# Optimization experiments

Hardware: AMD Instinct MI355X
Metric: run time of the kernel (lower is better)

Reference implementation:

```python
import math
import jax, jax.numpy as jnp
from jax import lax

D_MODEL = 1024
BATCH = 8
SEQ = 2048
DEPTH = 2

GRID_W = 64
CTX_LEN = 256
N_MIXERS = 2
N_HYENA = (DEPTH + 1) // 2
N_RGLRU = DEPTH // 2
D_FF = 2816
N_MOD = 9
MACARON = 0.5
NORM_EPS = 1e-6
POS_BASE = 10000.0
HY_WIDTH = D_MODEL
HY_SHORT = 3
HY_EMB = 33
HY_BANDS = (HY_EMB - 1) // 2
HY_FILTER_HIDDEN = 64
HY_FAST_DECAY = 0.3
HY_SLOW_DECAY = 1.5
HY_DECAY_TARGET = 1e-2
RG_WIDTH = D_MODEL
RG_HEADS = 4
RG_BLOCK = RG_WIDTH // RG_HEADS
RG_CONV = 4
RG_C = 8.0


F32 = jnp.float32


def rmsnorm(x, g):
    xf = x.astype(F32)
    y = xf * lax.rsqrt(jnp.mean(xf * xf, axis=-1, keepdims=True) + NORM_EPS)
    return (y * g.astype(F32)).astype(x.dtype)


def modulate(x, shift, scale):
    return x * (1 + scale) + shift


def dwconv(u, w, b):
    K = w.shape[0]
    L = u.shape[1]
    lo = (K - 1) // 2
    hi = K - 1 - lo
    up = jnp.pad(u, ((0, 0), (lo, hi), (0, 0)))
    out = b
    for k in range(K):
        out = out + up[:, k:k + L] * w[k]
    return out


def grid_pos_embed(L):
    rows = L // GRID_W
    row = jnp.repeat(jnp.arange(rows, dtype=F32), GRID_W)
    col = jnp.tile(jnp.arange(GRID_W, dtype=F32), rows)
    quarter = D_MODEL // 4
    omega = POS_BASE ** (-jnp.arange(quarter, dtype=F32) / quarter)
    def emb(p):
        ang = p[:, None] * omega[None]
        return jnp.concatenate([jnp.sin(ang), jnp.cos(ang)], axis=-1)
    return jnp.concatenate([emb(row), emb(col)], axis=-1)


def ffn_sublayer(x, shift, scale, gate, g_pre, g_post, w1, w3, w2):
    h = modulate(rmsnorm(x, g_pre), shift, scale)
    y = (jax.nn.silu(h @ w1) * (h @ w3)) @ w2
    return x + MACARON * gate * rmsnorm(y, g_post)


def hyena_filters(L, fw0, fb0, fw1, fb1, fw2, fb2, freq, fwout):
    t = jnp.linspace(0.0, 1.0, L, dtype=F32)[:, None]
    w = 2.0 * math.pi * jnp.arange(L, dtype=F32)[:, None] / L
    f = jnp.linspace(1e-4, HY_BANDS - 1, HY_BANDS, dtype=F32)[None]
    phase = f * w
    z = jnp.concatenate([t, jnp.cos(phase), -jnp.sin(phase)], axis=-1)
    hdn = jnp.sin(freq[0] * (z @ fw0 + fb0))
    hdn = jnp.sin(freq[1] * (hdn @ fw1 + fb1))
    hdn = jnp.sin(freq[2] * (hdn @ fw2 + fb2))
    filt = (hdn @ fwout).astype(F32)
    max_decay = math.log(HY_DECAY_TARGET) / HY_FAST_DECAY
    min_decay = math.log(HY_DECAY_TARGET) / HY_SLOW_DECAY
    deltas = jnp.abs(jnp.linspace(min_decay, max_decay, HY_WIDTH, dtype=F32))
    decay = jnp.exp(-t * deltas[None])
    return filt[:, :HY_WIDTH] * decay, filt[:, HY_WIDTH:] * decay


def bidir_long_conv(u, h_fwd, h_bwd, bias):
    L = u.shape[1]
    filt_circ = jnp.concatenate([h_fwd, jnp.zeros_like(h_fwd[:1]), h_bwd[:0:-1]], axis=0)
    k_f = jnp.fft.rfft(filt_circ, n=2 * L, axis=0)
    uf = u.astype(F32)
    u_f = jnp.fft.rfft(uf, n=2 * L, axis=1)
    y = jnp.fft.irfft(u_f * k_f[None], n=2 * L, axis=1)[:, :L]
    return (y + uf * bias.astype(F32)).astype(u.dtype)


def hyena_mixer(h, w_in, b_in, conv_w, conv_b, fw0, fb0, fw1, fb1, fw2, fb2, freq, fwout,
                filt_bias, w_out, b_out):
    L = h.shape[1]
    u = dwconv(h @ w_in + b_in, conv_w, conv_b)
    x0, x1, v = jnp.split(u, 3, axis=-1)
    h_fwd, h_bwd = hyena_filters(L, fw0, fb0, fw1, fb1, fw2, fb2, freq, fwout)
    y = x0 * bidir_long_conv(x1 * v, h_fwd, h_bwd, filt_bias)
    return y @ w_out + b_out


def rglru_coeffs(xc, wa, ba, wi, bi, lam):
    B, L, R = xc.shape
    xh = xc.reshape(B, L, RG_HEADS, RG_BLOCK)
    r = jax.nn.sigmoid((jnp.einsum('blhi,hij->blhj', xh, wa).reshape(B, L, R) + ba).astype(F32))
    i = jax.nn.sigmoid((jnp.einsum('blhi,hij->blhj', xh, wi).reshape(B, L, R) + bi).astype(F32))
    log_a = -RG_C * r * jax.nn.softplus(-lam.astype(F32))
    a = jnp.exp(log_a)
    b = jnp.sqrt(-jnp.expm1(2.0 * log_a)) * i * xc.astype(F32)
    return a, b


def linear_scan(a, b, h0, reverse):
    if h0 is not None:
        first = -1 if reverse else 0
        b = b.at[:, first].add(a[:, first] * h0)
    def combine(left, right):
        a_l, b_l = left
        a_r, b_r = right
        return a_r * a_l, a_r * b_l + b_r
    _, hs = lax.associative_scan(combine, (a, b), axis=1, reverse=reverse)
    return hs


def rglru_mixer(h_c, h_l, ctx_out, w_in, b_in, conv_w, conv_b, wa, ba, wi, bi, lam, w_out, b_out):
    def project(h):
        u = h @ w_in + b_in
        gate_br, rec_br = jnp.split(u, 2, axis=-1)
        return gate_br, dwconv(rec_br, conv_w, conv_b)
    g_c, xc_c = project(h_c)
    g_l, xc_l = project(h_l)
    y_l = 0.0
    y_c = 0.0
    for d, rev in enumerate((False, True)):
        a_c, b_c = rglru_coeffs(xc_c, wa[d], ba[d], wi[d], bi[d], lam[d])
        hs_c = linear_scan(a_c, b_c, None, rev)
        h_end = hs_c[:, 0] if rev else hs_c[:, -1]
        a_l, b_l = rglru_coeffs(xc_l, wa[d], ba[d], wi[d], bi[d], lam[d])
        y_l = y_l + linear_scan(a_l, b_l, h_end, rev)
        if ctx_out:
            y_c = y_c + hs_c
    out_l = ((y_l * jax.nn.gelu(g_l)) @ w_out + b_out).astype(h_l.dtype)
    out_c = ((y_c * jax.nn.gelu(g_c)) @ w_out + b_out).astype(h_c.dtype) if ctx_out else None
    return out_l, out_c


def setup_inputs(seed: int = 0) -> dict:
    key = jax.random.key(seed)
    ks = iter(jax.random.split(key, 64))
    def nrm(shape, scale):
        return jax.random.normal(next(ks), shape, F32) * scale
    D, F, R = D_MODEL, D_FF, RG_WIDTH
    H3 = 3 * HY_WIDTH
    FO = HY_FILTER_HIDDEN
    a_init = jax.random.uniform(next(ks), (N_RGLRU, 2, R), F32, 0.9, 0.999) ** (1.0 / RG_C)
    return {
        "x": nrm((BATCH, SEQ, D), 1.0),
        "c": nrm((BATCH, D), 1.0),
        "ctx": nrm((BATCH, CTX_LEN, D), 1.0),
        "c_ctx": nrm((D,), 1.0),
        "ada_w": nrm((DEPTH, D, N_MOD * D), D ** -0.5),
        "ada_b": nrm((DEPTH, N_MOD * D), 0.01),
        "norm_g": 1.0 + nrm((DEPTH, 6, D), 0.05),
        "ffn_w1": nrm((DEPTH, 2, D, F), D ** -0.5),
        "ffn_w3": nrm((DEPTH, 2, D, F), D ** -0.5),
        "ffn_w2": nrm((DEPTH, 2, F, D), F ** -0.5),
        "hy_w_in": nrm((N_HYENA, D, H3), D ** -0.5),
        "hy_b_in": nrm((N_HYENA, H3), 0.01),
        "hy_conv_w": nrm((N_HYENA, HY_SHORT, H3), HY_SHORT ** -0.5),
        "hy_conv_b": nrm((N_HYENA, H3), 0.01),
        "hy_fw0": nrm((N_HYENA, HY_EMB, FO), HY_EMB ** -0.5),
        "hy_fb0": nrm((N_HYENA, FO), 0.1),
        "hy_fw1": nrm((N_HYENA, FO, FO), FO ** -0.5),
        "hy_fb1": nrm((N_HYENA, FO), 0.1),
        "hy_fw2": nrm((N_HYENA, FO, FO), FO ** -0.5),
        "hy_fb2": nrm((N_HYENA, FO), 0.1),
        "hy_freq": 1.0 + nrm((N_HYENA, 3, FO), 0.05),
        "hy_fwout": nrm((N_HYENA, FO, 2 * HY_WIDTH), FO ** -0.5),
        "hy_filt_bias": nrm((N_HYENA, HY_WIDTH), 1.0),
        "hy_w_out": nrm((N_HYENA, HY_WIDTH, D), HY_WIDTH ** -0.5),
        "hy_b_out": nrm((N_HYENA, D), 0.01),
        "rg_w_in": nrm((N_RGLRU, D, 2 * R), D ** -0.5),
        "rg_b_in": nrm((N_RGLRU, 2 * R), 0.01),
        "rg_conv_w": nrm((N_RGLRU, RG_CONV, R), RG_CONV ** -0.5),
        "rg_conv_b": nrm((N_RGLRU, R), 0.01),
        "rg_wa": nrm((N_RGLRU, 2, RG_HEADS, RG_BLOCK, RG_BLOCK), RG_BLOCK ** -0.5),
        "rg_ba": nrm((N_RGLRU, 2, R), 0.01),
        "rg_wi": nrm((N_RGLRU, 2, RG_HEADS, RG_BLOCK, RG_BLOCK), RG_BLOCK ** -0.5),
        "rg_bi": nrm((N_RGLRU, 2, R), 0.01),
        "rg_lam": jnp.log(a_init) - jnp.log1p(-a_init),
        "rg_w_out": nrm((N_RGLRU, R, D), R ** -0.5),
        "rg_b_out": nrm((N_RGLRU, D), 0.01),
    }


def reference(x, c, ctx, c_ctx, ada_w, ada_b, norm_g, ffn_w1, ffn_w3, ffn_w2,
              hy_w_in, hy_b_in, hy_conv_w, hy_conv_b, hy_fw0, hy_fb0, hy_fw1, hy_fb1,
              hy_fw2, hy_fb2, hy_freq, hy_fwout, hy_filt_bias, hy_w_out, hy_b_out,
              rg_w_in, rg_b_in, rg_conv_w, rg_conv_b, rg_wa, rg_ba, rg_wi, rg_bi, rg_lam,
              rg_w_out, rg_b_out):
    L = x.shape[1]
    x = x + grid_pos_embed(L).astype(x.dtype)[None]
    s = ctx
    for i in range(DEPTH):
        kind = i % N_MIXERS
        j = i // N_MIXERS
        last = i == DEPTH - 1
        ctx_out = not last
        ctx_in = ctx_out or kind == 1
        g = norm_g[i]
        mod_l = jnp.split((jax.nn.silu(c) @ ada_w[i] + ada_b[i])[:, None, :], N_MOD, axis=-1)
        x = ffn_sublayer(x, mod_l[0], mod_l[1], mod_l[2], g[0], g[1],
                         ffn_w1[i, 0], ffn_w3[i, 0], ffn_w2[i, 0])
        if ctx_in:
            mod_c = jnp.split(jax.nn.silu(c_ctx) @ ada_w[i] + ada_b[i], N_MOD, axis=-1)
            s = ffn_sublayer(s, mod_c[0], mod_c[1], mod_c[2], g[0], g[1],
                             ffn_w1[i, 0], ffn_w3[i, 0], ffn_w2[i, 0])
            h_c = modulate(rmsnorm(s, g[2]), mod_c[3], mod_c[4])
        h_l = modulate(rmsnorm(x, g[2]), mod_l[3], mod_l[4])
        if kind == 0:
            hp = (hy_w_in[j], hy_b_in[j], hy_conv_w[j], hy_conv_b[j], hy_fw0[j], hy_fb0[j],
                  hy_fw1[j], hy_fb1[j], hy_fw2[j], hy_fb2[j], hy_freq[j], hy_fwout[j],
                  hy_filt_bias[j], hy_w_out[j], hy_b_out[j])
            y_l = hyena_mixer(h_l, *hp)
            y_c = hyena_mixer(h_c, *hp) if ctx_out else None
        else:
            y_l, y_c = rglru_mixer(h_c, h_l, ctx_out, rg_w_in[j], rg_b_in[j], rg_conv_w[j],
                                   rg_conv_b[j], rg_wa[j], rg_ba[j], rg_wi[j], rg_bi[j],
                                   rg_lam[j], rg_w_out[j], rg_b_out[j])
        x = x + mod_l[5] * rmsnorm(y_l, g[3])
        x = ffn_sublayer(x, mod_l[6], mod_l[7], mod_l[8], g[4], g[5],
                         ffn_w1[i, 1], ffn_w3[i, 1], ffn_w2[i, 1])
        if ctx_out:
            s = s + mod_c[5] * rmsnorm(y_c, g[3])
            s = ffn_sublayer(s, mod_c[6], mod_c[7], mod_c[8], g[4], g[5],
                             ffn_w1[i, 1], ffn_w3[i, 1], ffn_w2[i, 1])
    return x
```

## Files before the change

kernel.hip:

```cpp
#include <hip/hip_runtime.h>
#include <hip/hip_cooperative_groups.h>
#include <cstdio>
#include <cstdint>
namespace cg = cooperative_groups;

#define LAS __attribute__((address_space(3)))
typedef unsigned short bf16_t;
typedef short bf16x8 __attribute__((ext_vector_type(8)));
typedef float f32x4 __attribute__((ext_vector_type(4)));
typedef float f32x2 __attribute__((ext_vector_type(2)));
typedef unsigned u32x4 __attribute__((ext_vector_type(4)));
typedef unsigned u32x2 __attribute__((ext_vector_type(2)));

constexpr int T_ALL = 18432, T_LAT = 16384, DM = 1024, FF = 2816, SEQ = 2048, CTXL = 256, NB = 8;
constexpr int LDS_MAIN = 131072;
constexpr int LDS_BYTES = LDS_MAIN + 16;
constexpr int NPHASE = 26;
#define REPEAT_MASK 0u
constexpr size_t OFF_XS = 0;
constexpr size_t OFF_Y = OFF_XS + 8388608;
constexpr size_t OFF_H = OFF_Y + 37748736;
constexpr size_t OFF_BIG = OFF_H + 37748736;
constexpr size_t OFF_W = OFF_BIG + 113246208;
constexpr size_t OFF_MOD = OFF_W + 42991616;
constexpr size_t OFF_EXTRA = OFF_MOD + 663552;
constexpr size_t OFF_SP8 = OFF_EXTRA + 75497472;
constexpr size_t OFF_BAR = OFF_SP8 + 8192;
constexpr size_t WS_END = OFF_BAR + 16384;
constexpr size_t W_13_0 = 0, W_2_0 = 5767168, W_13_1 = 8650752, W_2_1 = 14417920, W_MIX = 17301504;
constexpr size_t W_HYIN = W_MIX, W_HYOUT = W_MIX + 3145728;
constexpr size_t W_RGIN = W_MIX, W_GATE = W_MIX + 2097152, W_RGOUT = W_MIX + 3145728;
constexpr size_t OFF_FILT = OFF_EXTRA;
constexpr size_t OFF_FILTC = OFF_EXTRA + 8388608;
constexpr size_t OFF_YP = OFF_EXTRA + 16777216;

#define PARG const __attribute__((address_space(4))) Params&
struct Params { const float* in[36]; float* out; unsigned char* ws; int ph_lo, ph_hi; };

__device__ __forceinline__ float bf2f(unsigned v) { return __uint_as_float(v << 16); }
__device__ __forceinline__ unsigned f2bf(float f) { unsigned u = __float_as_uint(f); u += 0x7FFFu + ((u >> 16) & 1u); return u >> 16; }
__device__ __forceinline__ unsigned pack2(float lo, float hi) { return f2bf(lo) | (f2bf(hi) << 16); }
__device__ __forceinline__ unsigned cvt_pk_bf16(float lo, float hi) { unsigned r; asm volatile("v_cvt_pk_bf16_f32 %0, %1, %2" : "=v"(r) : "v"(lo), "v"(hi)); return r; }
__device__ __forceinline__ float sigmoidf_(float x) { return 1.0f / (1.0f + __expf(-x)); }
__device__ __forceinline__ float siluf_(float x) { return x / (1.0f + __expf(-x)); }
__device__ __forceinline__ float geluf_(float x) { const float u = 0.7978845608f * (x + 0.044715f * x * x * x); const float e = __expf(2.0f * u); const float t = 1.0f - 2.0f / (e + 1.0f); return 0.5f * x * (1.0f + t); }
__device__ __forceinline__ float wave_sum(float v) {
#pragma unroll
    for (int o = 32; o > 0; o >>= 1) v += __shfl_xor(v, o, 64);
    return v;
}

namespace pg8 {
constexpr int BM = 256, BK = 64, HALF = 128, HTB = HALF * BK * 2, NXCD = 8, WGM = 8;
__host__ __device__ __forceinline__ int lds_byte(int r, int c) { const int st = (r >> 4) * 2 + (c >> 5), rr = r & 15, cc = c & 31, ob = rr * 64 + cc * 2; return st * 1024 + (ob ^ (((ob >> 9) & 1) << 5)); }
__host__ __device__ __forceinline__ void stage_rc(int b, int& R, int& C) { const int st = b / 1024, sb = b % 1024, swz = sb ^ (((sb >> 9) & 1) << 5); R = (st >> 1) * 16 + swz / 64; C = (st & 1) * 32 + (swz % 64) / 2; }
__host__ __device__ __forceinline__ int perm32(int rho) { const int n = rho >> 4, i = rho & 15; return 8 * (i >> 2) + 4 * n + (i & 3); }
struct Unit { int pm, pn, ks, nt, koff; };
struct Gemm { const bf16_t* A; const bf16_t* Bt; int M, N, K, lda, ldb, agrp, agoff; };
struct StaticOrder {
    int nM, nN, nwg, G, c, nctx, KS, ntt;
    __device__ void init(int M_main, int N, int K, int G_, int c_, int ctx_panels, int ks_) { nM = M_main / BM; nN = N / BM; nwg = nM * nN; G = G_; c = c_; nctx = ctx_panels; KS = ks_; ntt = K / BK; }
    __device__ bool next(int i, Unit& u) const {
        const long L = (long)i * G + c;
        if (L >= nwg) {
            int e = (int)(L - nwg); if (e >= nctx * nN * KS) return false;
            u.ks = e % KS; e /= KS; u.pn = e % nN; u.pm = 64 + e / nN; u.nt = ntt / KS; u.koff = u.ks * u.nt * BK; return true;
        }
        int wgid = (int)L; { const int q = nwg / NXCD, r = nwg % NXCD, xcd = wgid % NXCD, off = wgid / NXCD; wgid = (xcd < r ? xcd * (q + 1) : r * (q + 1) + (xcd - r) * q) + off; }
        const int nig = WGM * nN, gid = wgid / nig, fm = gid * WGM, gsz = (nM - fm) < WGM ? (nM - fm) : WGM;
        u.pm = fm + ((wgid % nig) % gsz); u.pn = (wgid % nig) / gsz; u.ks = 0; u.nt = ntt; u.koff = 0; return true;
    }
};

template <class Epi>
__device__ __forceinline__ void gemm_phase(LAS unsigned char* lds, const Gemm g, const StaticOrder& S, const Epi& E) {
    const int tid = threadIdx.x, wid = __builtin_amdgcn_readfirstlane(tid >> 6), lane = tid & 63, wr = wid >> 2, wc = wid & 3, fr = lane & 15, fq = lane >> 4;
    unsigned voffA[2], voffB[2];
#pragma unroll
    for (int i = 0; i < 2; ++i) { int R, C; stage_rc(tid * 16 + i * 8192, R, C); const int Rb = Epi::PERM ? ((R & ~31) + perm32(R & 31)) : R;
        voffA[i] = (unsigned)(R * g.lda + C) * 2u; voffB[i] = (unsigned)(Rb * g.ldb + C) * 2u; }
    const size_t kstep = (size_t)(BK * 2);
    const size_t hstepA = (size_t)HALF * g.lda * 2, hstepB = (size_t)HALF * g.ldb * 2;
    const size_t tstepA = 2 * hstepA, tstepB = 2 * hstepB;
    const unsigned ldsw = (unsigned)wid * 1024u;
    const int aoff = lds_byte(wr * 64 + fr, fq * 8), boff = lds_byte(wc * 32 + fr, fq * 8);
#define PG8_SA(b, h) (((b) * 2 + (h)) * HTB)
#define PG8_SB(b, h) ((4 + (b) * 2 + (h)) * HTB)
#define PG8_STAGE(bufoff, gbase, voff) do { _Pragma("unroll") for (int _i = 0; _i < 2; ++_i) \
        __builtin_amdgcn_global_load_lds((const unsigned*)((const char*)(gbase) + (voff)[_i]), (LAS unsigned*)(lds + (bufoff) + ldsw + _i * 8192), 16, 0, 0); } while (0)
#define PG8_LDA(dst, b, h) do { _Pragma("unroll") for (int m = 0; m < 4; ++m) _Pragma("unroll") for (int k = 0; k < 2; ++k) dst[m][k] = *(const LAS bf16x8*)(lds + PG8_SA(b, h) + aoff + m * 2048 + k * 1024); } while (0)
#define PG8_LDB(dst, b, h) do { _Pragma("unroll") for (int n = 0; n < 2; ++n) _Pragma("unroll") for (int k = 0; k < 2; ++k) dst[n][k] = *(const LAS bf16x8*)(lds + PG8_SB(b, h) + boff + n * 2048 + k * 1024); } while (0)
#define PG8_MMA(ai, bj, At, Bt) do { __builtin_amdgcn_s_setprio(1); _Pragma("unroll") for (int m = 0; m < 4; ++m) _Pragma("unroll") for (int n = 0; n < 2; ++n) _Pragma("unroll") for (int k = 0; k < 2; ++k) \
        acc[ai][bj][m][n] = __builtin_amdgcn_mfma_f32_16x16x32_bf16(Bt[n][k], At[m][k], acc[ai][bj][m][n], 0, 0, 0); __builtin_amdgcn_s_setprio(0); } while (0)
#define PG8_WAIT_V(n) asm volatile("s_waitcnt vmcnt(" #n ")" ::: "memory")
#define PG8_WAIT_L(n) asm volatile("s_waitcnt lgkmcnt(" #n ")" ::: "memory")
#define PG8_BAR __builtin_amdgcn_s_barrier()
#define PG8_SCHED __builtin_amdgcn_sched_barrier(0)
#define PG8_UA(u) ((const char*)g.A + (size_t)(u).pm * tstepA + (size_t)((u).pn / g.agrp) * (size_t)g.agoff * 2 + (size_t)(u).koff * 2)
// ... 112 lines not shown
                const int row = row0 + ai * HALF + m * 16;
                const float rb = rbias ? rbias[row] : 0.f;
                bf16_t* rowp = base + (size_t)row * ldc + col0;
#pragma unroll
                for (int bj = 0; bj < 2; ++bj) { f32x4 v0 = acc[ai][bj][m][0] + bv[bj][0] + rb, v1 = acc[ai][bj][m][1] + bv[bj][1] + rb;
                    u32x4 w; w.x = cvt_pk_bf16(v0[0], v0[1]); w.y = cvt_pk_bf16(v0[2], v0[3]); w.z = cvt_pk_bf16(v1[0], v1[1]); w.w = cvt_pk_bf16(v1[2], v1[3]);
                    *(u32x4*)(rowp + bj * HALF) = w; }
            }
    }
};
__device__ __forceinline__ float dpp_shr(float oldv, float v, int sh) {
    int r;
    switch (sh) {
    case 1: r = __builtin_amdgcn_update_dpp(__float_as_int(oldv), __float_as_int(v), 0x111, 0xf, 0xf, false); break;
    case 2: r = __builtin_amdgcn_update_dpp(__float_as_int(oldv), __float_as_int(v), 0x112, 0xf, 0xf, false); break;
    case 4: r = __builtin_amdgcn_update_dpp(__float_as_int(oldv), __float_as_int(v), 0x114, 0xf, 0xf, false); break;
    default: r = __builtin_amdgcn_update_dpp(__float_as_int(oldv), __float_as_int(v), 0x118, 0xf, 0xf, false); break;
    }
    return __int_as_float(r);
}
__device__ __forceinline__ float dpp_shl(float oldv, float v, int sh) {
    int r;
    switch (sh) {
    case 1: r = __builtin_amdgcn_update_dpp(__float_as_int(oldv), __float_as_int(v), 0x101, 0xf, 0xf, false); break;
    case 2: r = __builtin_amdgcn_update_dpp(__float_as_int(oldv), __float_as_int(v), 0x102, 0xf, 0xf, false); break;
    case 4: r = __builtin_amdgcn_update_dpp(__float_as_int(oldv), __float_as_int(v), 0x104, 0xf, 0xf, false); break;
    default: r = __builtin_amdgcn_update_dpp(__float_as_int(oldv), __float_as_int(v), 0x108, 0xf, 0xf, false); break;
    }
    return __int_as_float(r);
}
struct EpiGate {
    static constexpr bool PERM = false;
    unsigned* GA0; unsigned* GA1; const bf16_t* XC; const float* ba; const float* bi; const float* lam; f32x2* AGG;
    __device__ __forceinline__ void operator()(const f32x4 (&acc)[2][2][4][2], const Unit& u, int wr, int wc, int fr, int fq) const {
        const int row0 = u.pm * BM + wr * 64 + fr;
        const int ch0 = (u.pn >> 2) * 256 + (u.pn & 3) * 64 + wc * 16 + fq * 4;
        const bool isctx = u.pm >= 64;
        const int bseq = isctx ? (u.pm - 64) : (u.pm >> 3);
#pragma unroll
        for (int d = 0; d < 2; ++d) {
            unsigned* GA = d ? GA1 : GA0;
#pragma unroll
            for (int ai = 0; ai < 2; ++ai) {
                float Aq[4], Bq[4];
#pragma unroll
                for (int j = 0; j < 4; ++j) { Aq[j] = 1.f; Bq[j] = 0.f; }
#pragma unroll
                for (int m0 = 0; m0 < 4; ++m0) {
                    const int m = d ? 3 - m0 : m0;
                    const int row = row0 + ai * HALF + m * 16;
                    const f32x4 bav = *(const f32x4*)(ba + d * DM + ch0), biv = *(const f32x4*)(bi + d * DM + ch0), spv = *(const f32x4*)(lam + d * DM + ch0);
                    const u32x2 xr = *(const u32x2*)(XC + (size_t)row * DM + ch0);
                    const float xc[4] = {bf2f(xr.x & 0xffffu), bf2f(xr.x >> 16), bf2f(xr.y & 0xffffu), bf2f(xr.y >> 16)};
                    u32x4 w;
#pragma unroll
                    for (int j = 0; j < 4; ++j) {
                        const float rr = sigmoidf_(acc[ai][d][m][0][j] + bav[j]);
                        const float ii = sigmoidf_(acc[ai][d][m][1][j] + biv[j]);
                        const float la = rr * spv[j];
                        const float bb = sqrtf(fmaxf(1.0f - __expf(2.0f * la), 0.f)) * ii * xc[j];
                        w[j] = cvt_pk_bf16(la, bb);
                    }
                    *(u32x4*)(GA + (size_t)row * DM + ch0) = w;
#pragma unroll
                    for (int j = 0; j < 4; ++j) {
                        float a = __expf(bf2f(w[j] & 0xffffu)), b = bf2f(w[j] >> 16);
#pragma unroll
                        for (int sh = 1; sh < 16; sh <<= 1) {
                            const float ap = d ? dpp_shl(1.f, a, sh) : dpp_shr(1.f, a, sh);
                            const float bp = d ? dpp_shl(0.f, b, sh) : dpp_shr(0.f, b, sh);
                            b = a * bp + b; a = a * ap;
                        }
                        Bq[j] = a * Bq[j] + b; Aq[j] = a * Aq[j];
                    }
                    asm volatile("" ::: "memory");
                }
                if (fr == (d ? 0 : 15)) {
                    const int c64 = 2 * ai + wr;
                    int k;
                    if (isctx) k = d ? 3 - c64 : c64;
                    else { const int kl = (u.pm & 7) * 4 + c64; k = 4 + (d ? 31 - kl : kl); }
                    f32x2* dst = AGG + (((size_t)d * 8 + bseq) * 36 + k) * DM + ch0;
                    *(f32x4*)dst = (f32x4){Aq[0], Bq[0], Aq[1], Bq[1]};
                    *(f32x4*)(dst + 2) = (f32x4){Aq[2], Bq[2], Aq[3], Bq[3]};
                }
            }
        }
    }
};
}

__device__ __forceinline__ void convT_tile(LAS unsigned char* lds, const float* src, int N, int K, bf16_t* dst, int mode, int aux, int tile) {
    LAS float* t = (LAS float*)lds;
    const int ntn = N / 256, tk = tile / ntn, tn = tile % ntn, k0 = tk * 64, n0 = tn * 256, tid = threadIdx.x;
    {
        const int kk = tid >> 6, n4 = (tid & 63) * 4;
        f32x4 v[8];
#pragma unroll
        for (int i = 0; i < 8; ++i) v[i] = *(const f32x4*)(src + (size_t)(k0 + kk + 8 * i) * N + n0 + n4);
#pragma unroll
        for (int i = 0; i < 8; ++i)
#pragma unroll
            for (int j = 0; j < 4; ++j) t[(kk + 8 * i) * 257 + n4 + j] = v[i][j];
    }
    __syncthreads();
#pragma unroll
    for (int i = 0; i < 4; ++i) {
        const int pi = tid + 512 * i, n = pi >> 3, k8 = (pi & 7) * 8, ng = n0 + n;
        int row;
        if (mode == 0) row = ng;
        else if (mode == 1) row = (ng >> 7) * 256 + (ng & 127);
        else if (mode == 2) row = (ng >> 7) * 256 + 128 + (ng & 127);
        else { const int d = aux & 1, gate = (aux >> 1) & 1, h = aux >> 2; const int pn = 4 * h + (ng >> 6), q = ng & 63;
               row = 256 * pn + 128 * d + 32 * (q >> 4) + 16 * gate + (q & 15); }
        float v[8];
#pragma unroll
        for (int j = 0; j < 8; ++j) v[j] = t[(k8 + j) * 257 + n];
        u32x4 w; w.x = pack2(v[0], v[1]); w.y = pack2(v[2], v[3]); w.z = pack2(v[4], v[5]); w.w = pack2(v[6], v[7]);
        *(u32x4*)(dst + (size_t)row * K + k0 + k8) = w;
    }
    __syncthreads();
}

__device__ __forceinline__ int conv_items(PARG p, LAS unsigned char* lds, int layer, int tile) {
    bf16_t* W = (bf16_t*)(p.ws + OFF_W);
    int base = 0;
#define CONV_MAT(SRC, NN, KK, DST, MODE, AUX) { const int cnt = ((NN) / 256) * ((KK) / 64); if (tile >= base && tile < base + cnt) { convT_tile(lds, (SRC), (NN), (KK), (DST), (MODE), (AUX), tile - base); return -1; } base += cnt; }
    for (int s = 0; s < 2; ++s) {
        const size_t o = ((size_t)layer * 2 + s) * DM * FF;
        bf16_t* w13 = W + (s ? W_13_1 : W_13_0); bf16_t* w2 = W + (s ? W_2_1 : W_2_0);
        CONV_MAT(p.in[7] + o, FF, DM, w13, 1, 0)
        CONV_MAT(p.in[8] + o, FF, DM, w13, 2, 0)
        CONV_MAT(p.in[9] + o, DM, FF, w2, 0, 0)
    }
    if (layer == 0) {
        CONV_MAT(p.in[10], 3 * DM, DM, W + W_HYIN, 0, 0)
        CONV_MAT(p.in[23], DM, DM, W + W_HYOUT, 0, 0)
    } else {
        CONV_MAT(p.in[25], 2 * DM, DM, W + W_RGIN, 0, 0)
        CONV_MAT(p.in[34], DM, DM, W + W_RGOUT, 0, 0)
        for (int d = 0; d < 2; ++d) for (int h = 0; h < 4; ++h) {
            CONV_MAT(p.in[29] + ((size_t)d * 4 + h) * 65536, 256, 256, W + W_GATE, 3, d | (0 << 1) | (h << 2))
            CONV_MAT(p.in[31] + ((size_t)d * 4 + h) * 65536, 256, 256, W + W_GATE, 3, d | (1 << 1) | (h << 2))
        }
    }
#undef CONV_MAT
    return base;
}
__device__ __forceinline__ void convert_weights(PARG p, LAS unsigned char* lds, int layer) {
    const int total = conv_items(p, lds, layer, -1);
    for (int t = blockIdx.x; t < total; t += gridDim.x) conv_items(p, lds, layer, t);
}

__device__ __forceinline__ void ada_phase(PARG p, LAS unsigned char* lds) {
    LAS float* sc = (LAS float*)lds;
    LAS float* red = sc + 9 * 1024;
    const int tid = threadIdx.x;
    bool loaded = false;
    float* MOD = (float*)(p.ws + OFF_MOD);
    for (int item = blockIdx.x; item < 288; item += gridDim.x) {
        if (!loaded) {
            for (int i = tid; i < 9 * 1024; i += 512) { const float v = (i < 8192) ? p.in[1][i] : p.in[3][i - 8192]; sc[i] = siluf_(v); }
            __syncthreads(); loaded = true;
        }
        const int l = item / 144, n0 = (item % 144) * 64, kc = tid >> 6, col = tid & 63;
        const float* w = p.in[4] + (size_t)l * DM * 9216 + n0 + col;
        float a[9];
#pragma unroll
        for (int m = 0; m < 9; ++m) a[m] = 0.f;
#pragma unroll 1
        for (int k0 = kc * 128; k0 < kc * 128 + 128; k0 += 32) {
            float wv[32];
#pragma unroll
            for (int i = 0; i < 32; ++i) wv[i] = w[(size_t)(k0 + i) * 9216];
#pragma unroll
            for (int i = 0; i < 32; ++i)
#pragma unroll
                for (int m = 0; m < 9; ++m) a[m] += sc[m * 1024 + k0 + i] * wv[i];
        }
#pragma unroll
        for (int m = 0; m < 9; ++m) red[(kc * 9 + m) * 64 + col] = a[m];
        __syncthreads();
        for (int i = tid; i < 9 * 64; i += 512) {
            const int m = i >> 6, c2 = i & 63; float s = 0.f;
#pragma unroll
            for (int q = 0; q < 8; ++q) s += red[(q * 9 + m) * 64 + c2];
            MOD[((size_t)l * 9 + m) * 9216 + n0 + c2] = s + p.in[5][(size_t)l * 9216 + n0 + c2];
        }
        __syncthreads();
    }
    __syncthreads();
}

__device__ __forceinline__ void filter_item(PARG p, LAS unsigned char* lds, int L, int k0, bf16_t* FT, int ldq) {
    LAS float* zf = (LAS float*)lds;
    LAS float* hA = zf + 16 * 64;
    LAS float* hB = hA + 16 * 64;
    LAS float* W0 = hB + 16 * 64;
    LAS float* W1 = W0 + 33 * 64;
    LAS float* W2 = W1 + 64 * 64;
    const int tid = threadIdx.x, w = tid >> 6, lane = tid & 63;
    const float* fb0 = p.in[15]; const float* fb1 = p.in[17]; const float* fb2 = p.in[19]; const float* freq = p.in[20]; const float* fwout = p.in[21];
    for (int i = tid; i < 33 * 64; i += 512) W0[i] = p.in[14][i];
    for (int i = tid; i < 64 * 64; i += 512) { W1[i] = p.in[16][i]; W2[i] = p.in[18][i]; }
// ... 58 lines not shown
        const float delta = fabsf(min_decay + (float)c * ((max_decay - min_decay) / 1023.0f));
        bf16_t* dst = FT + (size_t)c * ldq;
#pragma unroll
        for (int i = 0; i < 16; ++i) {
            const int k = k0 + i;
            const float tk = (float)k / (float)(L - 1);
            const float val = acc[i] * __expf(-tk * delta);
            if (!bwd) dst[(L - 1) - k] = (bf16_t)f2bf(val);
            else if (k >= 1) dst[(L - 1) + k] = (bf16_t)f2bf(val);
        }
        if (k0 == 0 && !bwd) dst[2 * L - 1] = 0;
    }
    __syncthreads();
}
__device__ __forceinline__ void filter_phase(PARG p, LAS unsigned char* lds) {
    for (int item = (int)gridDim.x - 1 - (int)blockIdx.x; item < 144; item += gridDim.x) {
        if (item < 128) filter_item(p, lds, SEQ, item * 16, (bf16_t*)(p.ws + OFF_FILT), 4096);
        else filter_item(p, lds, CTXL, (item - 128) * 16, (bf16_t*)(p.ws + OFF_FILTC), 512);
    }
}

struct EwArgs { int init; int has_h; int nrows; float coef; int lres, gate_i, gpost_i; int lh, gpre_i, shift_i, scale_i; int nks; };
__device__ __forceinline__ void ew_phase(PARG p, const EwArgs a) {
    const int lane = threadIdx.x & 63, wv = threadIdx.x >> 6;
    const float* MOD = (const float*)(p.ws + OFF_MOD);
    const float* NG = p.in[6];
    const bf16_t* Y = (const bf16_t*)(p.ws + OFF_Y);
    bf16_t* H = (bf16_t*)(p.out);
    for (int row = blockIdx.x * 8 + wv; row < a.nrows; row += gridDim.x * 8) {
        const int midx = row < T_LAT ? (row >> 11) : 8;
        bf16_t* xp = (bf16_t*)(p.ws + OFF_H) + (size_t)row * DM;
        f32x4 x[4], g[4], sh[4], scl[4];
        if (a.has_h) {
#pragma unroll
            for (int q = 0; q < 4; ++q) {
                const int col = q * 256 + lane * 4;
                g[q] = *(const f32x4*)(NG + ((size_t)a.lh * 6 + a.gpre_i) * DM + col);
                sh[q] = *(const f32x4*)(MOD + ((size_t)a.lh * 9 + midx) * 9216 + a.shift_i * DM + col);
                scl[q] = *(const f32x4*)(MOD + ((size_t)a.lh * 9 + midx) * 9216 + a.scale_i * DM + col);
            }
        }
        if (a.init) {
            if (row < T_LAT) {
                const int t = row & (SEQ - 1); const float pr = (float)(t >> 6), pc = (float)(t & 63);
#pragma unroll
                for (int q = 0; q < 4; ++q) {
                    const int col = q * 256 + lane * 4;
                    f32x4 v = *(const f32x4*)(p.in[0] + (size_t)row * DM + col);
#pragma unroll
                    for (int j = 0; j < 4; ++j) {
                        const int d = col + j, i = d & 255;
                        const float om = __expf(-(float)i * (9.210340371976184f / 256.0f));
                        const float ang = ((d < 512) ? pr : pc) * om;
                        v[j] += ((d >> 8) & 1) ? cosf(ang) : sinf(ang);
                    }
                    x[q] = v;
                }
            } else {
#pragma unroll
                for (int q = 0; q < 4; ++q) x[q] = *(const f32x4*)(p.in[2] + (size_t)(row - T_LAT) * DM + q * 256 + lane * 4);
            }
        } else {
            f32x4 y[4], gt[4], gp[4]; u32x2 yr[4]; float ss = 0.f;
#pragma unroll
            for (int q = 0; q < 4; ++q) {
                const int col = q * 256 + lane * 4;
                { const u32x2 xv = *(const u32x2*)(xp + col); x[q] = (f32x4){bf2f(xv.x & 0xffffu), bf2f(xv.x >> 16), bf2f(xv.y & 0xffffu), bf2f(xv.y >> 16)}; }
                yr[q] = *(const u32x2*)(Y + (size_t)row * DM + col);
                gt[q] = *(const f32x4*)(MOD + ((size_t)a.lres * 9 + midx) * 9216 + a.gate_i * DM + col);
                gp[q] = *(const f32x4*)(NG + ((size_t)a.lres * 6 + a.gpost_i) * DM + col);
            }
#pragma unroll
            for (int q = 0; q < 4; ++q) {
                y[q] = (f32x4){bf2f(yr[q].x & 0xffffu), bf2f(yr[q].x >> 16), bf2f(yr[q].y & 0xffffu), bf2f(yr[q].y >> 16)};
                if (row >= T_LAT) for (int k = 0; k + 1 < a.nks; ++k) {
                    const u32x2 pr2 = *(const u32x2*)((const bf16_t*)(p.ws + OFF_YP) + ((size_t)k * 2048 + (row - T_LAT)) * DM + q * 256 + lane * 4);
                    y[q] = y[q] + (f32x4){bf2f(pr2.x & 0xffffu), bf2f(pr2.x >> 16), bf2f(pr2.y & 0xffffu), bf2f(pr2.y >> 16)};
                }
#pragma unroll
                for (int j = 0; j < 4; ++j) ss += y[q][j] * y[q][j];
            }
            ss = wave_sum(ss);
            const float r = a.coef * rsqrtf(ss * (1.0f / DM) + 1e-6f);
#pragma unroll
            for (int q = 0; q < 4; ++q) x[q] = x[q] + (r * gt[q]) * (y[q] * gp[q]);
        }
        if (!a.has_h) {
#pragma unroll
            for (int q = 0; q < 4; ++q) *(f32x4*)(p.out + (size_t)row * DM + q * 256 + lane * 4) = x[q];
        } else {
#pragma unroll
            for (int q = 0; q < 4; ++q) { u32x2 w; w.x = pack2(x[q][0], x[q][1]); w.y = pack2(x[q][2], x[q][3]); *(u32x2*)(xp + q * 256 + lane * 4) = w; }
        }
        if (a.has_h) {
            float ss = 0.f;
#pragma unroll
            for (int q = 0; q < 4; ++q)
#pragma unroll
                for (int j = 0; j < 4; ++j) ss += x[q][j] * x[q][j];
            ss = wave_sum(ss);
            const float r = rsqrtf(ss * (1.0f / DM) + 1e-6f);
#pragma unroll
            for (int q = 0; q < 4; ++q) {
                const int col = q * 256 + lane * 4;
                const f32x4 h = (x[q] * r) * g[q] * (scl[q] + 1.0f) + sh[q];
                u32x2 w; w.x = pack2(h[0], h[1]); w.y = pack2(h[2], h[3]);
                *(u32x2*)(H + (size_t)row * DM + col) = w;
// ... 195 lines not shown
    const unsigned* GA0 = (const unsigned*)(p.ws + OFF_BIG + 37748736); const unsigned* GA1 = (const unsigned*)(p.ws + OFF_EXTRA);
    f32x2* AGG = (f32x2*)(p.ws + OFF_Y);
    const int lane = threadIdx.x & 63, wv = threadIdx.x >> 6;
    for (int item = blockIdx.x * 8 + wv; item < 2 * 8 * 36 * 16; item += gridDim.x * 8) {
        const int cg_ = item & 15, k = (item >> 4) % 36, b = ((item >> 4) / 36) & 7, dir = (item >> 4) / 288;
        const int ch = cg_ * 64 + lane;
        const unsigned* GA = dir ? GA1 : GA0;
        const int r0 = scan_row(dir, b, 64 * k); const int step = dir ? -1 : 1;
        float A = 1.f, Bv = 0.f;
#pragma unroll 16
        for (int s = 0; s < 64; ++s) {
            const unsigned v = GA[(size_t)(r0 + step * s) * DM + ch];
            const float a = __expf(bf2f(v & 0xffffu)), bb = bf2f(v >> 16);
            A *= a; Bv = a * Bv + bb;
        }
        AGG[(((size_t)dir * 8 + b) * 36 + k) * DM + ch] = (f32x2){A, Bv};
    }
}
__device__ __forceinline__ void scan_out_phase(PARG p) {
    const unsigned* GA0 = (const unsigned*)(p.ws + OFF_BIG + 37748736); const unsigned* GA1 = (const unsigned*)(p.ws + OFF_EXTRA);
    const f32x2* AGG = (const f32x2*)(p.ws + OFF_Y);
    const bf16_t* G = (const bf16_t*)(p.ws + OFF_BIG);
    bf16_t* H = (bf16_t*)(p.out);
    const int lane = threadIdx.x & 63, wv = threadIdx.x >> 6;
    for (int item = blockIdx.x * 8 + wv; item < 8 * 32 * 16; item += gridDim.x * 8) {
        const int cg_ = item & 15, kl = (item >> 4) & 31, b = item >> 9;
        const int ch = cg_ * 64 + lane;
        float hf = 0.f, hr = 0.f;
        {
            const f32x2* ag0 = AGG + ((size_t)0 * 8 + b) * 36 * DM + ch; const int n0 = 4 + kl;
            const f32x2* ag1 = AGG + ((size_t)1 * 8 + b) * 36 * DM + ch; const int n1 = 4 + (31 - kl);
#pragma unroll 1
            for (int k0 = 0; k0 < 36; k0 += 12) {
                f32x2 v0[12], v1[12];
#pragma unroll
                for (int k = 0; k < 12; ++k) { v0[k] = (k0 + k < n0) ? ag0[(size_t)(k0 + k) * DM] : (f32x2){1.f, 0.f}; v1[k] = (k0 + k < n1) ? ag1[(size_t)(k0 + k) * DM] : (f32x2){1.f, 0.f}; }
#pragma unroll
                for (int k = 0; k < 12; ++k) { hf = v0[k].x * hf + v0[k].y; hr = v1[k].x * hr + v1[k].y; }
            }
            asm volatile("" ::: "memory");
        }
        const int row0 = b * SEQ + kl * 64;
        float hs[64];
#pragma unroll
        for (int s = 0; s < 64; ++s) {
            const unsigned v = GA0[(size_t)(row0 + s) * DM + ch];
            hf = __expf(bf2f(v & 0xffffu)) * hf + bf2f(v >> 16); hs[s] = hf;
        }
#pragma unroll
        for (int s = 63; s >= 0; --s) {
            const unsigned v = GA1[(size_t)(row0 + s) * DM + ch];
            hr = __expf(bf2f(v & 0xffffu)) * hr + bf2f(v >> 16);
            const float g = bf2f(G[(size_t)(row0 + s) * DM + ch]);
            H[(size_t)(row0 + s) * DM + ch] = (bf16_t)f2bf((hs[s] + hr) * geluf_(g));
        }
    }
}


#define XB_TMO      128
#define XB_XCNT(j)  (256  + 64 * (j))
#define XB_XSUB(j)  (1280 + 64 * (j))
#define XB_XGEN(j)  (2304 + 64 * (j))
#define XB_TOP      3328
#define XB_TOPGEN   3392
#define XCD_BAR_WORDS 3456
#define XB_SPIN_CAP (1u << 18)
__device__ __forceinline__ unsigned xb_ld(unsigned* p)              { return __hip_atomic_load(p, __ATOMIC_RELAXED, __HIP_MEMORY_SCOPE_AGENT); }
__device__ __forceinline__ unsigned xb_add(unsigned* p, unsigned v) { return __hip_atomic_fetch_add(p, v, __ATOMIC_RELAXED, __HIP_MEMORY_SCOPE_AGENT); }
__device__ __forceinline__ unsigned xb_xcc_id() { return (unsigned)__builtin_amdgcn_s_getreg((3 << 11) | 20) & 0xFu; }
#define XB_SPIN(cond, bar) do { unsigned _sp = 0; while (cond) { __builtin_amdgcn_s_sleep(1); \
    if ((++_sp & 255u) == 0u) { if (xb_ld(&(bar)[XB_TMO])) break; if (_sp > XB_SPIN_CAP) { atomicAdd(&(bar)[XB_TMO], 1u); break; } } } } while (0)
struct XcdBarrier { unsigned* bar; unsigned x; volatile LAS unsigned* st; };
__device__ __forceinline__ XcdBarrier xcd_barrier_post(unsigned* bar, volatile LAS unsigned* st) {
    XcdBarrier b; b.bar = bar; b.x = xb_xcc_id(); b.st = st;
    if (threadIdx.x == 0) (void)xb_add(&bar[XB_XCNT(b.x)], 1u);
    return b;
}
__device__ __forceinline__ void xcd_barrier_complete(unsigned* bar, unsigned x, unsigned& nloc, unsigned& nx) {
    const unsigned G = gridDim.x * gridDim.y * gridDim.z;
    unsigned sum, cnt, mine, sp = 0u;
    for (;;) {
        sum = 0u; cnt = 0u; mine = 0u;
#pragma unroll
        for (unsigned j = 0; j < 16; ++j) { const unsigned c = xb_ld(&bar[XB_XCNT(j)]); sum += c; cnt += (c > 0u) ? 1u : 0u; mine = (j == x) ? c : mine; }
        if (sum == G) break;
        __builtin_amdgcn_s_sleep(1);
        if ((++sp & 255u) == 0u) { if (xb_ld(&bar[XB_TMO])) break; if (sp > XB_SPIN_CAP) { atomicAdd(&bar[XB_TMO], 1u); break; } }
    }
    nloc = mine > 0u ? mine : 1u; nx = cnt > 0u ? cnt : 1u;
}
__device__ __forceinline__ void xcd_barrier(const XcdBarrier& b) {
    asm volatile("s_waitcnt vmcnt(0)" ::: "memory");
    __syncthreads();
    if (threadIdx.x == 0) {
        unsigned* bar = b.bar;
        __builtin_amdgcn_s_waitcnt(0);
        unsigned nloc = b.st[0], nx = b.st[1];
        if (nloc == 0u) { xcd_barrier_complete(bar, b.x, nloc, nx); b.st[0] = nloc; b.st[1] = nx; }
        const unsigned old = xb_add(&bar[XB_XSUB(b.x)], 1u);
        const unsigned gen = old / nloc;
        if (old + 1u == (gen + 1u) * nloc) {
            __builtin_amdgcn_fence(__ATOMIC_RELEASE, "agent");
            asm volatile("s_waitcnt vmcnt(0)" ::: "memory");
            const unsigned og = xb_add(&bar[XB_TOP], 1u);
            const unsigned tg = og / nx;
            if (og + 1u == (tg + 1u) * nx) xb_add(&bar[XB_TOPGEN], 1u);
            else XB_SPIN(xb_ld(&bar[XB_TOPGEN]) == tg, bar);
            __builtin_amdgcn_fence(__ATOMIC_ACQUIRE, "agent");
            xb_add(&bar[XB_XGEN(b.x)], 1u);
            asm volatile("s_waitcnt vmcnt(0)" ::: "memory");
        } else {
            XB_SPIN(xb_ld(&bar[XB_XGEN(b.x)]) == gen, bar);
            __builtin_amdgcn_fence(__ATOMIC_ACQUIRE, "agent");
            asm volatile("s_waitcnt vmcnt(0)" ::: "memory");
        }
    }
    __syncthreads();
}

__device__ __forceinline__ void run_gemm1(PARG p, LAS unsigned char* lds, int s, int M) {
    const bf16_t* W = (const bf16_t*)(p.ws + OFF_W);
    pg8::Gemm g{(const bf16_t*)(p.out), W + (s ? W_13_1 : W_13_0), M, 2 * FF, DM, DM, DM, 1 << 20, 0};
    pg8::StaticOrder S; S.init(T_LAT, g.N, g.K, gridDim.x, blockIdx.x, (M - T_LAT) / 256, 1);
    pg8::EpiSwiglu E{(bf16_t*)(p.ws + OFF_BIG)};
    pg8::gemm_phase(lds, g, S, E);
}
__device__ __forceinline__ void run_gemm2(PARG p, LAS unsigned char* lds, int s, int M) {
    const bf16_t* W = (const bf16_t*)(p.ws + OFF_W);
    pg8::Gemm g{(const bf16_t*)(p.ws + OFF_BIG), W + (s ? W_2_1 : W_2_0), M, DM, FF, FF, FF, 1 << 20, 0};
    pg8::StaticOrder S; S.init(T_LAT, g.N, g.K, gridDim.x, blockIdx.x, (M - T_LAT) / 256, 2);
    pg8::EpiBf16 E{(bf16_t*)(p.ws + OFF_Y), DM, nullptr, nullptr, 0, 0, (bf16_t*)(p.ws + OFF_YP)};
    pg8::gemm_phase(lds, g, S, E);
}

#ifndef PHSEL
#define PHSEL -1
#endif
__device__ __forceinline__ void run_phase(PARG p, LAS unsigned char* lds, int ph) {
    const bf16_t* W = (const bf16_t*)(p.ws + OFF_W);
    switch (ph) {
    case 0: if (PHSEL >= 0 && PHSEL != 0) break; ada_phase(p, lds); filter_phase(p, lds); convert_weights(p, lds, 0); break;
    case 1: if (PHSEL >= 0 && PHSEL != 1) break; ew_phase(p, EwArgs{1, 1, T_ALL, 0.f, 0, 0, 0, 0, 0, 0, 1, 1}); break;
    case 2: if (PHSEL >= 0 && PHSEL != 2) break; run_gemm1(p, lds, 0, T_ALL); break;
    case 3: if (PHSEL >= 0 && PHSEL != 3) break; run_gemm2(p, lds, 0, T_ALL); break;
    case 4: if (PHSEL >= 0 && PHSEL != 4) break; ew_phase(p, EwArgs{0, 1, T_ALL, 0.5f, 0, 2, 1, 0, 2, 3, 4, 2}); break;
    case 5: if (PHSEL >= 0 && PHSEL != 5) break; {
        pg8::Gemm g{W + W_HYIN, (const bf16_t*)(p.out), 3 * DM, T_ALL, DM, DM, DM, 1 << 20, 0};
        pg8::StaticOrder S; S.init(g.M, g.N, g.K, gridDim.x, blockIdx.x, 0, 1);
        pg8::EpiBf16 E{(bf16_t*)(p.ws + OFF_BIG), T_ALL, nullptr, p.in[11], 0, 0, nullptr};
        pg8::gemm_phase(lds, g, S, E);
    } break;
    case 6: if (PHSEL >= 0 && PHSEL != 6) break; longconv_phase(p, lds); break;
    case 7: if (PHSEL >= 0 && PHSEL != 7) break; transpose_phase(p, lds); break;
    case 8: if (PHSEL >= 0 && PHSEL != 8) break; {
        pg8::Gemm g{(const bf16_t*)(p.out), W + W_HYOUT, T_ALL, DM, DM, DM, DM, 1 << 20, 0};
        pg8::StaticOrder S; S.init(T_LAT, g.N, g.K, gridDim.x, blockIdx.x, 8, 4);
        pg8::EpiBf16 E{(bf16_t*)(p.ws + OFF_Y), DM, p.in[24], nullptr, 0, 0, (bf16_t*)(p.ws + OFF_YP)};
        pg8::gemm_phase(lds, g, S, E);
    } break;
    case 9: if (PHSEL >= 0 && PHSEL != 9) break; ew_phase(p, EwArgs{0, 1, T_ALL, 1.0f, 0, 5, 3, 0, 4, 6, 7, 4}); break;
    case 10: if (PHSEL >= 0 && PHSEL != 10) break; run_gemm1(p, lds, 1, T_ALL); break;
    case 11: if (PHSEL >= 0 && PHSEL != 11) break; run_gemm2(p, lds, 1, T_ALL); break;
    case 12: if (PHSEL >= 0 && PHSEL != 12) break; ew_phase(p, EwArgs{0, 1, T_ALL, 0.5f, 0, 8, 5, 1, 0, 0, 1, 2}); convert_weights(p, lds, 1);
        if (blockIdx.x == gridDim.x - 1) for (int i = threadIdx.x; i < 2 * DM; i += 512) ((float*)(p.ws + OFF_SP8))[i] = -8.0f * log1pf(__expf(-p.in[33][i]));
        break;
    case 13: if (PHSEL >= 0 && PHSEL != 13) break; run_gemm1(p, lds, 0, T_ALL); break;
    case 14: if (PHSEL >= 0 && PHSEL != 14) break; run_gemm2(p, lds, 0, T_ALL); break;
    case 15: if (PHSEL >= 0 && PHSEL != 15) break; ew_phase(p, EwArgs{0, 1, T_ALL, 0.5f, 1, 2, 1, 1, 2, 3, 4, 2}); break;
    case 16: if (PHSEL >= 0 && PHSEL != 16) break; {
        pg8::Gemm g{(const bf16_t*)(p.out), W + W_RGIN, T_ALL, 2 * DM, DM, DM, DM, 1 << 20, 0};
        pg8::StaticOrder S; S.init(T_LAT, g.N, g.K, gridDim.x, blockIdx.x, 8, 1);
        pg8::EpiBf16 E{(bf16_t*)(p.ws + OFF_BIG), DM, p.in[26], nullptr, DM, (size_t)T_ALL * DM, nullptr};
        pg8::gemm_phase(lds, g, S, E);
    } break;
    case 17: if (PHSEL >= 0 && PHSEL != 17) break; rgconv_phase(p); break;
    case 18: if (PHSEL >= 0 && PHSEL != 18) break; {
        pg8::Gemm g{(const bf16_t*)(p.out), W + W_GATE, T_ALL, 4096, 256, DM, 256, 4, 256};
        pg8::StaticOrder S; S.init(T_LAT, g.N, g.K, gridDim.x, blockIdx.x, 8, 1);
        pg8::EpiGate E{(unsigned*)(p.ws + OFF_BIG + 37748736), (unsigned*)(p.ws + OFF_EXTRA), (const bf16_t*)(p.out), p.in[30], p.in[32], (const float*)(p.ws + OFF_SP8), (f32x2*)(p.ws + OFF_Y)};
        pg8::gemm_phase(lds, g, S, E);
    } break;
    case 19: break;
    case 20: if (PHSEL >= 0 && PHSEL != 20) break; scan_out_phase(p); break;
    case 21: if (PHSEL >= 0 && PHSEL != 21) break; {
        pg8::Gemm g{(const bf16_t*)(p.out), W + W_RGOUT, T_LAT, DM, DM, DM, DM, 1 << 20, 0};
        pg8::StaticOrder S; S.init(T_LAT, g.N, g.K, gridDim.x, blockIdx.x, 0, 1);
        pg8::EpiBf16 E{(bf16_t*)(p.ws + OFF_Y), DM, p.in[35], nullptr, 0, 0, nullptr};
        pg8::gemm_phase(lds, g, S, E);
    } break;
    case 22: if (PHSEL >= 0 && PHSEL != 22) break; ew_phase(p, EwArgs{0, 1, T_LAT, 1.0f, 1, 5, 3, 1, 4, 6, 7, 1}); break;
    case 23: if (PHSEL >= 0 && PHSEL != 23) break; run_gemm1(p, lds, 1, T_LAT); break;
    case 24: if (PHSEL >= 0 && PHSEL != 24) break; run_gemm2(p, lds, 1, T_LAT); break;
    case 25: if (PHSEL >= 0 && PHSEL != 25) break; ew_phase(p, EwArgs{0, 0, T_LAT, 0.5f, 1, 8, 5, 0, 0, 0, 0, 1}); break;
    default: break;
    }
}

__global__ void __launch_bounds__(512, 2) mega_kernel(Params p) {
    extern __shared__ __attribute__((aligned(16))) unsigned char shm[];
    LAS unsigned char* lds = (LAS unsigned char*)shm;
    cg::grid_group grid = cg::this_grid();
    typedef const __attribute__((address_space(4))) Params* KP;
    const KP kp = (KP)__builtin_amdgcn_kernarg_segment_ptr();
    volatile LAS unsigned* st = (volatile LAS unsigned*)(lds + LDS_MAIN);
    if (threadIdx.x == 0) { st[0] = 0u; st[1] = 0u; }
    __syncthreads();
    XcdBarrier xb; xb.bar = nullptr; xb.x = 0; xb.st = st;
    if (kp->ph_hi - kp->ph_lo > 1) xb = xcd_barrier_post((unsigned*)(kp->ws + OFF_BAR), st);
    if (kp->ph_hi > 4096) grid.sync();
#define PH(k) { KP q = kp; asm volatile("" : "+s"(q)); const int lo_ = q->ph_lo, hi_ = q->ph_hi; if (lo_ <= (k) && (k) < hi_) { run_phase(*q, lds, (k)); if ((REPEAT_MASK >> (k)) & 1u) { xcd_barrier(xb); run_phase(*q, lds, (k)); } if ((k) + 1 < hi_) xcd_barrier(xb); } }
    PH(0) PH(1) PH(2) PH(3) PH(4) PH(5) PH(6) PH(7) PH(8) PH(9) PH(10) PH(11) PH(12) PH(13) PH(14) PH(15) PH(16) PH(17) PH(18) PH(20) PH(21) PH(22) PH(23) PH(24) PH(25)
#undef PH
}

#ifndef N_LAUNCH_MODE
#define N_LAUNCH_MODE 0
#endif

extern "C" void kernel_launch(void* const* d_in, const int* in_sizes, int n_in, void* d_out, int out_size, void* d_ws, size_t ws_size, hipStream_t stream) {
// ... 29 lines not shown
```

Before: 2.375 ms.

## Split weight conversion, overlap second half with first GEMM, use fast math intrinsics

Weight conversion is split into two sets. Only the first-FFN w1/w3 matrices are converted up front; the rest (w2, mixer weights, second FFN) are converted by blocks 48+ right after the first GEMM1 phase, so that work overlaps GEMM tail/idle blocks instead of sitting on the critical path. Sigmoid/silu/gelu switch to hardware reciprocal, sin/cos to fast intrinsics, and the RG-LRU gate epilogue reuses one exp instead of computing two. Fast approximations slightly change numerics, and the overlap assumes blocks >=48 are idle or lightly loaded during GEMM1.

```diff
diff --git a/kernel.hip b/kernel.hip
--- a/kernel.hip
+++ b/kernel.hip
@@ -41,9 +41,9 @@
 __device__ __forceinline__ unsigned f2bf(float f) { unsigned u = __float_as_uint(f); u += 0x7FFFu + ((u >> 16) & 1u); return u >> 16; }
 __device__ __forceinline__ unsigned pack2(float lo, float hi) { return f2bf(lo) | (f2bf(hi) << 16); }
 __device__ __forceinline__ unsigned cvt_pk_bf16(float lo, float hi) { unsigned r; asm volatile("v_cvt_pk_bf16_f32 %0, %1, %2" : "=v"(r) : "v"(lo), "v"(hi)); return r; }
-__device__ __forceinline__ float sigmoidf_(float x) { return 1.0f / (1.0f + __expf(-x)); }
-__device__ __forceinline__ float siluf_(float x) { return x / (1.0f + __expf(-x)); }
-__device__ __forceinline__ float geluf_(float x) { const float u = 0.7978845608f * (x + 0.044715f * x * x * x); const float e = __expf(2.0f * u); const float t = 1.0f - 2.0f / (e + 1.0f); return 0.5f * x * (1.0f + t); }
+__device__ __forceinline__ float sigmoidf_(float x) { return __builtin_amdgcn_rcpf(1.0f + __expf(-x)); }
+__device__ __forceinline__ float siluf_(float x) { return x * __builtin_amdgcn_rcpf(1.0f + __expf(-x)); }
+__device__ __forceinline__ float geluf_(float x) { const float u = 0.7978845608f * (x + 0.044715f * x * x * x); const float e = __expf(2.0f * u); const float t = 1.0f - 2.0f * __builtin_amdgcn_rcpf(e + 1.0f); return 0.5f * x * (1.0f + t); }
 __device__ __forceinline__ float wave_sum(float v) {
 #pragma unroll
     for (int o = 32; o > 0; o >>= 1) v += __shfl_xor(v, o, 64);
@@ -262,19 +262,21 @@
                     const f32x4 bav = *(const f32x4*)(ba + d * DM + ch0), biv = *(const f32x4*)(bi + d * DM + ch0), spv = *(const f32x4*)(lam + d * DM + ch0);
                     const u32x2 xr = *(const u32x2*)(XC + (size_t)row * DM + ch0);
                     const float xc[4] = {bf2f(xr.x & 0xffffu), bf2f(xr.x >> 16), bf2f(xr.y & 0xffffu), bf2f(xr.y >> 16)};
-                    u32x4 w;
+                    u32x4 w; float av[4];
 #pragma unroll
                     for (int j = 0; j < 4; ++j) {
                         const float rr = sigmoidf_(acc[ai][d][m][0][j] + bav[j]);
                         const float ii = sigmoidf_(acc[ai][d][m][1][j] + biv[j]);
                         const float la = rr * spv[j];
-                        const float bb = sqrtf(fmaxf(1.0f - __expf(2.0f * la), 0.f)) * ii * xc[j];
+                        const float ar = __expf(bf2f(cvt_pk_bf16(la, 0.f) & 0xffffu));
+                        av[j] = ar;
+                        const float bb = __builtin_amdgcn_sqrtf(fmaxf(1.0f - ar * ar, 0.f)) * ii * xc[j];
                         w[j] = cvt_pk_bf16(la, bb);
                     }
                     *(u32x4*)(GA + (size_t)row * DM + ch0) = w;
 #pragma unroll
                     for (int j = 0; j < 4; ++j) {
-                        float a = __expf(bf2f(w[j] & 0xffffu)), b = bf2f(w[j] >> 16);
+                        float a = av[j], b = bf2f(w[j] >> 16);
 #pragma unroll
                         for (int sh = 1; sh < 16; sh <<= 1) {
                             const float ap = d ? dpp_shl(1.f, a, sh) : dpp_shr(1.f, a, sh);
@@ -332,34 +334,40 @@
     __syncthreads();
 }
 
-__device__ __forceinline__ int conv_items(PARG p, LAS unsigned char* lds, int layer, int tile) {
+__device__ __forceinline__ int conv_items(PARG p, LAS unsigned char* lds, int layer, int set, int tile) {
     bf16_t* W = (bf16_t*)(p.ws + OFF_W);
     int base = 0;
 #define CONV_MAT(SRC, NN, KK, DST, MODE, AUX) { const int cnt = ((NN) / 256) * ((KK) / 64); if (tile >= base && tile < base + cnt) { convT_tile(lds, (SRC), (NN), (KK), (DST), (MODE), (AUX), tile - base); return -1; } base += cnt; }
-    for (int s = 0; s < 2; ++s) {
-        const size_t o = ((size_t)layer * 2 + s) * DM * FF;
-        bf16_t* w13 = W + (s ? W_13_1 : W_13_0); bf16_t* w2 = W + (s ? W_2_1 : W_2_0);
-        CONV_MAT(p.in[7] + o, FF, DM, w13, 1, 0)
-        CONV_MAT(p.in[8] + o, FF, DM, w13, 2, 0)
-        CONV_MAT(p.in[9] + o, DM, FF, w2, 0, 0)
-    }
-    if (layer == 0) {
-        CONV_MAT(p.in[10], 3 * DM, DM, W + W_HYIN, 0, 0)
-        CONV_MAT(p.in[23], DM, DM, W + W_HYOUT, 0, 0)
+    if (set == 0) {
+        const size_t o = ((size_t)layer * 2 + 0) * DM * FF;
+        CONV_MAT(p.in[7] + o, FF, DM, W + W_13_0, 1, 0)
+        CONV_MAT(p.in[8] + o, FF, DM, W + W_13_0, 2, 0)
     } else {
-        CONV_MAT(p.in[25], 2 * DM, DM, W + W_RGIN, 0, 0)
-        CONV_MAT(p.in[34], DM, DM, W + W_RGOUT, 0, 0)
-        for (int d = 0; d < 2; ++d) for (int h = 0; h < 4; ++h) {
-            CONV_MAT(p.in[29] + ((size_t)d * 4 + h) * 65536, 256, 256, W + W_GATE, 3, d | (0 << 1) | (h << 2))
-            CONV_MAT(p.in[31] + ((size_t)d * 4 + h) * 65536, 256, 256, W + W_GATE, 3, d | (1 << 1) | (h << 2))
-        }
+        const size_t o0 = ((size_t)layer * 2 + 0) * DM * FF, o1 = ((size_t)layer * 2 + 1) * DM * FF;
+        CONV_MAT(p.in[9] + o0, DM, FF, W + W_2_0, 0, 0)
+        if (layer == 0) {
+            CONV_MAT(p.in[10], 3 * DM, DM, W + W_HYIN, 0, 0)
+            CONV_MAT(p.in[23], DM, DM, W + W_HYOUT, 0, 0)
+        } else {
+            CONV_MAT(p.in[25], 2 * DM, DM, W + W_RGIN, 0, 0)
+            for (int d = 0; d < 2; ++d) for (int h = 0; h < 4; ++h) {
+                CONV_MAT(p.in[29] + ((size_t)d * 4 + h) * 65536, 256, 256, W + W_GATE, 3, d | (0 << 1) | (h << 2))
+                CONV_MAT(p.in[31] + ((size_t)d * 4 + h) * 65536, 256, 256, W + W_GATE, 3, d | (1 << 1) | (h << 2))
+            }
+            CONV_MAT(p.in[34], DM, DM, W + W_RGOUT, 0, 0)
+        }
+        CONV_MAT(p.in[7] + o1, FF, DM, W + W_13_1, 1, 0)
+        CONV_MAT(p.in[8] + o1, FF, DM, W + W_13_1, 2, 0)
+        CONV_MAT(p.in[9] + o1, DM, FF, W + W_2_1, 0, 0)
     }
 #undef CONV_MAT
     return base;
 }
-__device__ __forceinline__ void convert_weights(PARG p, LAS unsigned char* lds, int layer) {
-    const int total = conv_items(p, lds, layer, -1);
-    for (int t = blockIdx.x; t < total; t += gridDim.x) conv_items(p, lds, layer, t);
+__device__ __forceinline__ void convert_weights(PARG p, LAS unsigned char* lds, int layer, int set, int first_blk) {
+    const int total = conv_items(p, lds, layer, set, -1);
+    const int nb = (int)gridDim.x - first_blk;
+    if ((int)blockIdx.x < first_blk) return;
+    for (int t = (int)blockIdx.x - first_blk; t < total; t += nb) conv_items(p, lds, layer, set, t);
 }
 
 __device__ __forceinline__ void ada_phase(PARG p, LAS unsigned char* lds) {
@@ -524,7 +532,7 @@
                         const int d = col + j, i = d & 255;
                         const float om = __expf(-(float)i * (9.210340371976184f / 256.0f));
                         const float ang = ((d < 512) ? pr : pc) * om;
-                        v[j] += ((d >> 8) & 1) ? cosf(ang) : sinf(ang);
+                        v[j] += ((d >> 8) & 1) ? __cosf(ang) : __sinf(ang);
                     }
                     x[q] = v;
                 }
@@ -826,7 +834,7 @@
             const unsigned v = GA1[(size_t)(row0 + s) * DM + ch];
             hr = __expf(bf2f(v & 0xffffu)) * hr + bf2f(v >> 16);
             const float g = bf2f(G[(size_t)(row0 + s) * DM + ch]);
-            H[(size_t)(row0 + s) * DM + ch] = (bf16_t)f2bf((hs[s] + hr) * geluf_(g));
+            H[(size_t)(row0 + s) * DM + ch] = (bf16_t)(cvt_pk_bf16((hs[s] + hr) * geluf_(g), 0.f) & 0xffffu);
         }
     }
 }
@@ -914,9 +922,9 @@
 __device__ __forceinline__ void run_phase(PARG p, LAS unsigned char* lds, int ph) {
     const bf16_t* W = (const bf16_t*)(p.ws + OFF_W);
     switch (ph) {
-    case 0: if (PHSEL >= 0 && PHSEL != 0) break; ada_phase(p, lds); filter_phase(p, lds); convert_weights(p, lds, 0); break;
+    case 0: if (PHSEL >= 0 && PHSEL != 0) break; ada_phase(p, lds); filter_phase(p, lds); convert_weights(p, lds, 0, 0, 0); break;
     case 1: if (PHSEL >= 0 && PHSEL != 1) break; ew_phase(p, EwArgs{1, 1, T_ALL, 0.f, 0, 0, 0, 0, 0, 0, 1, 1}); break;
-    case 2: if (PHSEL >= 0 && PHSEL != 2) break; run_gemm1(p, lds, 0, T_ALL); break;
+    case 2: if (PHSEL >= 0 && PHSEL != 2) break; run_gemm1(p, lds, 0, T_ALL); convert_weights(p, lds, 0, 1, 48); break;
     case 3: if (PHSEL >= 0 && PHSEL != 3) break; run_gemm2(p, lds, 0, T_ALL); break;
     case 4: if (PHSEL >= 0 && PHSEL != 4) break; ew_phase(p, EwArgs{0, 1, T_ALL, 0.5f, 0, 2, 1, 0, 2, 3, 4, 2}); break;
     case 5: if (PHSEL >= 0 && PHSEL != 5) break; {
@@ -936,10 +944,10 @@
     case 9: if (PHSEL >= 0 && PHSEL != 9) break; ew_phase(p, EwArgs{0, 1, T_ALL, 1.0f, 0, 5, 3, 0, 4, 6, 7, 4}); break;
     case 10: if (PHSEL >= 0 && PHSEL != 10) break; run_gemm1(p, lds, 1, T_ALL); break;
     case 11: if (PHSEL >= 0 && PHSEL != 11) break; run_gemm2(p, lds, 1, T_ALL); break;
-    case 12: if (PHSEL >= 0 && PHSEL != 12) break; ew_phase(p, EwArgs{0, 1, T_ALL, 0.5f, 0, 8, 5, 1, 0, 0, 1, 2}); convert_weights(p, lds, 1);
+    case 12: if (PHSEL >= 0 && PHSEL != 12) break; ew_phase(p, EwArgs{0, 1, T_ALL, 0.5f, 0, 8, 5, 1, 0, 0, 1, 2}); convert_weights(p, lds, 1, 0, 0);
         if (blockIdx.x == gridDim.x - 1) for (int i = threadIdx.x; i < 2 * DM; i += 512) ((float*)(p.ws + OFF_SP8))[i] = -8.0f * log1pf(__expf(-p.in[33][i]));
         break;
-    case 13: if (PHSEL >= 0 && PHSEL != 13) break; run_gemm1(p, lds, 0, T_ALL); break;
+    case 13: if (PHSEL >= 0 && PHSEL != 13) break; run_gemm1(p, lds, 0, T_ALL); convert_weights(p, lds, 1, 1, 48); break;
     case 14: if (PHSEL >= 0 && PHSEL != 14) break; run_gemm2(p, lds, 0, T_ALL); break;
     case 15: if (PHSEL >= 0 && PHSEL != 15) break; ew_phase(p, EwArgs{0, 1, T_ALL, 0.5f, 1, 2, 1, 1, 2, 3, 4, 2}); break;
     case 16: if (PHSEL >= 0 && PHSEL != 16) break; {
```

Measured after the change: 2.267 ms. 1.05x faster.
